# Kernel optimization log

Hardware: AMD Instinct MI355X
Metric: run time of the kernel (lower is better)

## Reference

```python
"""Hybrid decoder block with parallel head groups (Hymba-style integration).

Each layer does the following.
  h = RMSNorm(x)
  [B, C, xa | q, k, v] = h @ W_in          (one combined input projection)
  group A (short gated conv): ya = B * causal_dwconv3(C * xa), then a per-group RMSNorm
  group B (differential attention, rotary on q/k): yb = subLN(softmax(q1 k1^T) - lam * softmax(q2 k2^T)) V * (1 - lam_init)
  x = x + concat([ya, yb]) @ W_out          (one output projection)
  x = x + W_down( silu(g) * u ),  [g, u] = causal_dwconv3(RMSNorm(x) @ W_up) + b
The output is RMSNorm(x) after DEPTH layers.

Inputs: x (BATCH, SEQ, D_MODEL) float32, plus per-layer parameters stacked on a leading DEPTH axis.
Output: (BATCH, SEQ, D_MODEL).
"""
import math
import jax, jax.numpy as jnp
from jax import lax

D_MODEL = 1024
BATCH = 16
SEQ = 2048
DEPTH = 1

MIX_WIDTH = D_MODEL
CONV_WIDTH = MIX_WIDTH // 2
SHORT_CONV_K = 3
ATTN_WIDTH = MIX_WIDTH - CONV_WIDTH
ATTN_HALF_DIM = 64
ATTN_V_DIM = 2 * ATTN_HALF_DIM
ATTN_HEADS = ATTN_WIDTH // ATTN_V_DIM
QK_WIDTH = ATTN_HEADS * 2 * ATTN_HALF_DIM
IN_WIDTH = 3 * CONV_WIDTH + 2 * QK_WIDTH + ATTN_WIDTH
D_FF = 256 * ((int(8 * D_MODEL / 3) + 255) // 256)
FFN_CONV_K = 3
ROPE_THETA = 10000.0
NORM_EPS = 1e-6
SUBLN_EPS = 1e-5
Q_BLOCK = 128


def rmsnorm(x, g, eps=NORM_EPS):
    xf = x.astype(jnp.float32)
    y = xf * lax.rsqrt(jnp.mean(xf * xf, axis=-1, keepdims=True) + eps)
    return (y * g.astype(jnp.float32)).astype(x.dtype)


def causal_dwconv(u, w):
    k = w.shape[0]
    s = u.shape[1]
    up = jnp.pad(u, ((0, 0), (k - 1, 0), (0, 0)))
    y = up[:, 0:s] * w[0]
    for j in range(1, k):
        y = y + up[:, j:j + s] * w[j]
    return y


def rope_tables(seq, dim):
    inv = ROPE_THETA ** (-jnp.arange(0, dim, 2, dtype=jnp.float32) / dim)
    ang = jnp.arange(seq, dtype=jnp.float32)[:, None] * inv[None, :]
    return jnp.cos(ang), jnp.sin(ang)


def apply_rope(x, cos, sin):
    half = x.shape[-1] // 2
    xf = x.astype(jnp.float32)
    x1, x2 = xf[..., :half], xf[..., half:]
    c = cos[None, :, None, :]
    s = sin[None, :, None, :]
    return jnp.concatenate([x1 * c - x2 * s, x2 * c + x1 * s], axis=-1).astype(x.dtype)


def diff_attention(q, k, v, lam, subln_g, lambda_init):
    b, s = q.shape[0], q.shape[1]
    q = q * (ATTN_HALF_DIM ** -0.5)
    outs = []
    for i in range(s // Q_BLOCK):
        s0 = i * Q_BLOCK
        e = s0 + Q_BLOCK
        qb = q[:, s0:e]
        kb = k[:, :e]
        vb = v[:, :e]
        sc = jnp.einsum('bqhd,bkhd->bhqk', qb, kb).astype(jnp.float32)
        mask = (s0 + jnp.arange(Q_BLOCK))[:, None] >= jnp.arange(e)[None, :]
        sc = jnp.where(mask[None, None], sc, -jnp.inf)
        p = jax.nn.softmax(sc, axis=-1).reshape(b, ATTN_HEADS, 2, Q_BLOCK, e)
        a = p[:, :, 0] - lam * p[:, :, 1]
        outs.append(jnp.einsum('bhqk,bkhe->bqhe', a.astype(vb.dtype), vb))
    o = jnp.concatenate(outs, axis=1)
    o = rmsnorm(o, subln_g, SUBLN_EPS) * (1.0 - lambda_init)
    return o.reshape(b, s, ATTN_HEADS * ATTN_V_DIM)


def setup_inputs(seed: int = 0) -> dict:
    key = jax.random.key(seed)
    ks = jax.random.split(key, 18)
    f32 = jnp.float32
    nrm = lambda k, shape, scale: jax.random.normal(k, shape, f32) * scale
    return {
        "x": nrm(ks[0], (BATCH, SEQ, D_MODEL), 1.0),
        "norm1_g": 1.0 + nrm(ks[1], (DEPTH, D_MODEL), 0.02),
        "w_in": nrm(ks[2], (DEPTH, D_MODEL, IN_WIDTH), D_MODEL ** -0.5),
        "short_conv_w": nrm(ks[3], (DEPTH, SHORT_CONV_K, CONV_WIDTH), SHORT_CONV_K ** -0.5),
        "mix_a_norm_g": 1.0 + nrm(ks[4], (DEPTH, CONV_WIDTH), 0.02),
        "lambda_q1": nrm(ks[5], (DEPTH, ATTN_HALF_DIM), 0.1),
        "lambda_k1": nrm(ks[6], (DEPTH, ATTN_HALF_DIM), 0.1),
        "lambda_q2": nrm(ks[7], (DEPTH, ATTN_HALF_DIM), 0.1),
        "lambda_k2": nrm(ks[8], (DEPTH, ATTN_HALF_DIM), 0.1),
        "subln_g": 1.0 + nrm(ks[9], (DEPTH, ATTN_V_DIM), 0.02),
        "w_out": nrm(ks[10], (DEPTH, MIX_WIDTH, D_MODEL), MIX_WIDTH ** -0.5),
        "norm2_g": 1.0 + nrm(ks[11], (DEPTH, D_MODEL), 0.02),
        "w_up": nrm(ks[12], (DEPTH, D_MODEL, 2 * D_FF), D_MODEL ** -0.5),
        "ffn_conv_w": nrm(ks[13], (DEPTH, FFN_CONV_K, 2 * D_FF), FFN_CONV_K ** -0.5),
        "ffn_conv_b": nrm(ks[14], (DEPTH, 2 * D_FF), 0.01),
        "w_down": nrm(ks[15], (DEPTH, D_FF, D_MODEL), D_FF ** -0.5),
        "final_g": 1.0 + nrm(ks[16], (D_MODEL,), 0.02),
    }


def reference(x, norm1_g, w_in, short_conv_w, mix_a_norm_g, lambda_q1, lambda_k1,
              lambda_q2, lambda_k2, subln_g, w_out, norm2_g, w_up, ffn_conv_w,
              ffn_conv_b, w_down, final_g):
    b, s, _ = x.shape
    cos, sin = rope_tables(s, ATTN_HALF_DIM)
    c1 = CONV_WIDTH
    c2 = 2 * CONV_WIDTH
    c3 = 3 * CONV_WIDTH
    c4 = c3 + QK_WIDTH
    c5 = c4 + QK_WIDTH
    for l in range(DEPTH):
        lambda_init = 0.8 - 0.6 * math.exp(-0.3 * l)
        h = rmsnorm(x, norm1_g[l])
        proj = h @ w_in[l]
        gate_b = proj[..., 0:c1]
        gate_c = proj[..., c1:c2]
        xa = proj[..., c2:c3]
        q = proj[..., c3:c4].reshape(b, s, 2 * ATTN_HEADS, ATTN_HALF_DIM)
        k = proj[..., c4:c5].reshape(b, s, 2 * ATTN_HEADS, ATTN_HALF_DIM)
        v = proj[..., c5:].reshape(b, s, ATTN_HEADS, ATTN_V_DIM)
        ya = gate_b * causal_dwconv(gate_c * xa, short_conv_w[l])
        ya = rmsnorm(ya, mix_a_norm_g[l])
        q = apply_rope(q, cos, sin)
        k = apply_rope(k, cos, sin)
        lam = (jnp.exp(jnp.sum(lambda_q1[l].astype(jnp.float32) * lambda_k1[l].astype(jnp.float32)))
               - jnp.exp(jnp.sum(lambda_q2[l].astype(jnp.float32) * lambda_k2[l].astype(jnp.float32)))
               + lambda_init)
        yb = diff_attention(q, k, v, lam, subln_g[l], lambda_init)
        x = x + jnp.concatenate([ya, yb], axis=-1) @ w_out[l]
        h = rmsnorm(x, norm2_g[l])
        up = causal_dwconv(h @ w_up[l], ffn_conv_w[l]) + ffn_conv_b[l]
        g, u = up[..., :D_FF], up[..., D_FF:]
        x = x + (jax.nn.silu(g) * u) @ w_down[l]
    return rmsnorm(x, final_g)
```

## Files before the change

kernel.hip:

```cpp
#include <hip/hip_runtime.h>
#include <hip/hip_cooperative_groups.h>
#include <cstdio>
#include <cstdint>
#include <cmath>
namespace pg8 {
#define PG8_LAS __attribute__((address_space(3)))
typedef unsigned short bf16_t;
typedef short bf16x8 __attribute__((ext_vector_type(8)));
typedef float f32x4 __attribute__((ext_vector_type(4)));
typedef unsigned u32x4 __attribute__((ext_vector_type(4)));
constexpr int BM = 256, BK = 64, HALF = 128, HTB = HALF * BK * 2  , STAGE_BYTES = 8 * HTB, NXCD = 8, WGM = 8;

__host__ __device__ __forceinline__ int lds_byte(int r, int c) { const int st = (r >> 4) * 2 + (c >> 5), rr = r & 15, cc = c & 31, ob = rr * 64 + cc * 2; return st * 1024 + (ob ^ (((ob >> 9) & 1) << 5)); }
__host__ __device__ __forceinline__ void stage_rc(int b, int& R, int& C) { const int st = b / 1024, sb = b % 1024, swz = sb ^ (((sb >> 9) & 1) << 5); R = (st >> 1) * 16 + swz / 64; C = (st & 1) * 32 + (swz % 64) / 2; }
__host__ __device__ __forceinline__ int perm32(int rho) { const int n = rho >> 4, i = rho & 15; return 8 * (i >> 2) + 4 * n + (i & 3); }

struct Unit { int pm, pn; };
struct Gemm { const bf16_t* A; const bf16_t* Bt; int M, N, K; };

struct StaticOrder {
    int nM, nN, nwg, G, c;
    __host__ __device__ void init(int M, int N, int G_, int c_) { nM = M / BM; nN = N / BM; nwg = nM * nN; G = G_; c = c_; }
    __host__ __device__ bool next(int i, Unit& u) const {
        const long L = (long)i * G + c; if (L >= nwg) return false;
// ... 325 lines not shown
    #undef PK
  }
}

#ifndef ATTN_STORE16
#define ATTN_STORE16(p,v) (*(u32x4*)(p)=(v))
#endif
template<int THRL> __device__ __forceinline__ void attn_unit(int b,int qb,const bf16*Q,const bf16*__restrict__ K,const bf16*__restrict__ V,bf16*O,char*shm){
  int tid_=threadIdx.x; asm volatile("":"+v"(tid_));
  const int tid=tid_,lane=tid&63,r32=lane&31,hi=lane>>5; const int wid=__builtin_amdgcn_readfirstlane(tid>>6);
  const long rowbase=(long)b*SEQ; const int q0=qb*QB;
  const bf16*Qw=Q+(rowbase+q0+wid*QBLK)*PQ;
  const bf16*Kh=K+rowbase*PQ,*Vh=V+rowbase*PQ;
  const unsigned lds0=(unsigned)(uintptr_t)shm;
  float*wsf=(float*)(shm+LDS_WS)+wid*64;
  const bf16*ksrc=Kh+(long)lane*PQ+wid*8;
  const bf16*vsrc=Vh+(long)(16*(wid&3)+(lane>>2))*PQ+(wid>>2)*32+(lane&3)*8;
  const unsigned kdst=lds0+LDS_K+wid*1024, vdst=lds0+LDS_V+wid*1024;
  #define DMA_K(t,slot) glds16(ksrc+(long)(t)*KVBLK*PQ,(unsigned)__builtin_amdgcn_readfirstlane(kdst+(slot)))
  #define DMA_V(t,slot) glds16(vsrc+(long)(t)*KVBLK*PQ,(unsigned)__builtin_amdgcn_readfirstlane(vdst+(slot)))
  const int vb0=(int)(lds0+LDS_V)+((lane>>4)&1)*32+(lane&3)*8+(4*hi+((lane&15)>>2))*64;
  const char*Kbase=shm+LDS_K; bf16x8 kf[8];
  const lds_cptr shm3=(lds_cptr)shm; const lds_cptr kp0=shm3+LDS_K+hi*1024+r32*16; const lds_cptr vp0=shm3+LDS_V+((lane>>4)&1)*32+(lane&3)*8+(4*hi+((lane&15)>>2))*64;
  const int NT=(q0+QB)/KVBLK;
  DMA_K(0,0);DMA_V(0,0);DMA_K(1,SLOTB);
  bf16x8 qr[4];
  #pragma unroll
  for(int d0=0;d0<4;++d0)qr[d0]=*reinterpret_cast<const bf16x8*>(&Qw[(long)r32*PQ+d0*16+hi*8]);
  float mhat=0.f,l_reg=0.f;f32x16 o[2];o[0]=f32x16{};o[1]=f32x16{};f32x16 negm=f32x16{};asm volatile("":"+v"(negm));
  const int qrel=wid*QBLK+r32;
  #define CMASK(P0,P1,t) do{int jb_=(t)-(NT-4); if(jb_>=0)cmask(P0,P1,jb_,qrel,hi);}while(0)
  bool resc=false;
  #define START(P0,P1) do{ const float rm=rowmax(P0,P1); resc=false; \
    { const float dl=rm; mhat=fadd_s(mhat,dl); \
      _Pragma("unroll") for(int r=0;r<16;++r){P0[r]=fsub_s(P0[r],dl);P1[r]=fsub_s(P1[r],dl);} \
      _Pragma("unroll") for(int r=0;r<16;++r)negm[r]=-mhat; asm volatile("":"+v"(negm)); } \
    _Pragma("unroll") for(int r=0;r<16;++r)P0[r]=__builtin_amdgcn_exp2f(P0[r]); }while(0)
  #define RESC() do{ if(resc){ asm volatile("s_waitcnt lgkmcnt(0)":::"memory"); \
      _Pragma("unroll") for(int d_=0;d_<2;++d_) _Pragma("unroll") for(int r=0;r<16;++r)o[d_][r]*=wsf[crow(r,hi)]; } }while(0)
  f32x16 pA0,pA1,pB0,pB1;
  int sl_prev=0,sl_cur=0,sl_next=SLOTB;
  #define ROT() do{sl_prev=sl_cur;sl_cur=sl_next;sl_next=(sl_next==(NSLOT-1)*SLOTB)?0:sl_next+SLOTB;}while(0)
  DMA_K(2,2*SLOTB);
  WAIT_BAR(3);
  qkt(pA0,pA1,Kbase,qr,negm,r32,hi);asm volatile("s_nop 15\n\ts_nop 7":"+v"(pA0),"+v"(pA1));CMASK(pA0,pA1,0);
  START(pA0,pA1);
  _Pragma("unroll") for(int r=0;r<16;++r)pA1[r]=__builtin_amdgcn_exp2f(pA1[r]);
  WAIT_BAR(0);
  DMA_K(3,0);DMA_V(1,SLOTB);
  ROT();
  kload8(kf,kp0+sl_cur);
  WAIT_BAR(2);
  s16x4 vlo[8],vhi[8]; u32x4 pw0,pw1,pw2,pw3;
  #define PKW(P,B) cvtpk_s(P[B],P[B+1])
  #define PAF(k) __builtin_bit_cast(bf16x8,pw##k)
  #define VFR(i) (bf16x8){vlo[i][0],vlo[i][1],vlo[i][2],vlo[i][3],vhi[i][0],vhi[i][1],vhi[i][2],vhi[i][3]}
  #define PIN(x) asm volatile("":"+v"(x))
  #define MX3(a,b,c) __builtin_fmaxf(__builtin_fmaxf((a),(b)),(c))
  #define GAPA(MF,A0,A1,A2,A3,W0,W1,PW) do{ MF; sacc+=A0; sacc+=A1; sacc+=A2; sacc+=A3; PIN(sacc); W0; W1; PIN(PW); SBAR(); }while(0)
  #define EX(v) __builtin_amdgcn_exp2f(v)
  #define GAPB(MF,X,B) do{ MF; X[B]=EX(X[B]); X[B+1]=EX(X[B+1]); X[B+2]=EX(X[B+2]); X[B+3]=EX(X[B+3]); PIN(X); SBAR(); }while(0)
  #define VRD(i) do{ vlo[i]=vtr(vp_+(((i)>>2)*4096+((i)&3)*1024)); vhi[i]=vtr(vp_+(((i)>>2)*4096+((i)&3)*1024+512)); }while(0)
  #define KRD(G,j) do{ if(G){ kload2(kf,kp0+sl_next,j); SBAR(); } }while(0)
  #define STEP(C0,C1,P0,P1,t,GK,GV,GL) do{ SBAR(); \
    const lds_cptr vp_=vp0+sl_prev; \
    VRD(0); SBAR(); float sacc=(P0[0]+P0[1]); \
    GAPA(C0=__builtin_amdgcn_mfma_f32_32x32x16_bf16(kf[0],qr[0],negm,0,0,0), P0[2],P0[3],P0[4],P0[5],     pw0[0]=PKW(P0,0), pw0[1]=PKW(P0,2), pw0); \
    VRD(4); SBAR(); GAPA(C1=__builtin_amdgcn_mfma_f32_32x32x16_bf16(kf[1],qr[0],negm,0,0,0), P0[6],P0[7],P0[8],P0[9],     pw0[2]=PKW(P0,4), pw0[3]=PKW(P0,6), pw0); \
    VRD(1); SBAR(); GAPA(C0=__builtin_amdgcn_mfma_f32_32x32x16_bf16(kf[2],qr[1],C0,0,0,0),   P0[10],P0[11],P0[12],P0[13], pw1[0]=PKW(P0,8), pw1[1]=PKW(P0,10), pw1); \
    VRD(5); SBAR(); GAPA(C1=__builtin_amdgcn_mfma_f32_32x32x16_bf16(kf[3],qr[1],C1,0,0,0),   P0[14],P0[15],P1[0],P1[1],   pw1[2]=PKW(P0,12),pw1[3]=PKW(P0,14), pw1); \
    VRD(2); SBAR(); GAPA(C0=__builtin_amdgcn_mfma_f32_32x32x16_bf16(kf[4],qr[2],C0,0,0,0),   P1[2],P1[3],P1[4],P1[5],     pw2[0]=PKW(P1,0), pw2[1]=PKW(P1,2), pw2); \
    VRD(6); SBAR(); GAPA(C1=__builtin_amdgcn_mfma_f32_32x32x16_bf16(kf[5],qr[2],C1,0,0,0),   P1[6],P1[7],P1[8],P1[9],     pw2[2]=PKW(P1,4), pw2[3]=PKW(P1,6), pw2); \
    VRD(3); SBAR(); GAPA(C0=__builtin_amdgcn_mfma_f32_32x32x16_bf16(kf[6],qr[3],C0,0,0,0),   P1[10],P1[11],P1[12],P1[13], pw3[0]=PKW(P1,8), pw3[1]=PKW(P1,10), pw3); \
    VRD(7); SBAR(); GAPA(C1=__builtin_amdgcn_mfma_f32_32x32x16_bf16(kf[7],qr[3],C1,0,0,0),   P1[14],P1[15],0.f,0.f,       pw3[2]=PKW(P1,12),pw3[3]=PKW(P1,14), pw3); \
    l_reg+=sacc; \
    if(GK){DMA_K((t)+3,sl_cur);} if(GV){DMA_V((t)+1,sl_next);} \
    CMASK(C0,C1,t); \
    { float a=MX3(C0[0],C0[1],C1[0]),b=MX3(C0[2],C0[3],C1[1]); a=MX3(a,C1[2],C1[3]); \
      _Pragma("unroll") for(int r=4;r<16;r+=4){a=MX3(a,C0[r],C0[r+1]);b=MX3(b,C0[r+2],C0[r+3]);a=MX3(a,C1[r],C1[r+1]);b=MX3(b,C1[r+2],C1[r+3]);} \
      float rm=__builtin_fmaxf(a,b); { auto rr=__builtin_amdgcn_permlane32_swap(__float_as_uint(rm),__float_as_uint(rm),false,false); rm=__builtin_fmaxf(__uint_as_float(rr[0]),__uint_as_float(rr[1])); } \
      resc=false; \
      if(__builtin_expect(__any(rm>(float)THRL),0)){ const float dl=__builtin_fmaxf(rm,0.f); mhat+=dl; \
        _Pragma("unroll") for(int r=0;r<16;++r){C0[r]-=dl;C1[r]-=dl;} \
        _Pragma("unroll") for(int r=0;r<16;++r)negm[r]=-mhat; asm volatile("":"+v"(negm)); \
        const float f=__builtin_amdgcn_exp2f(-dl); l_reg*=f; if(hi==0)wsf[r32]=f; resc=true; } } \
    SBAR(); \
    GAPB(o[0]=__builtin_amdgcn_mfma_f32_32x32x16_bf16(PAF(0),VFR(0),o[0],0,0,0), C0,0); \
    GAPB(o[1]=__builtin_amdgcn_mfma_f32_32x32x16_bf16(PAF(0),VFR(4),o[1],0,0,0), C0,4); \
    KRD(GL,0); GAPB(o[0]=__builtin_amdgcn_mfma_f32_32x32x16_bf16(PAF(1),VFR(1),o[0],0,0,0), C0,8); \
    KRD(GL,1); GAPB(o[1]=__builtin_amdgcn_mfma_f32_32x32x16_bf16(PAF(1),VFR(5),o[1],0,0,0), C0,12); \
    KRD(GL,2); GAPB(o[0]=__builtin_amdgcn_mfma_f32_32x32x16_bf16(PAF(2),VFR(2),o[0],0,0,0), C1,0); \
    KRD(GL,3); GAPB(o[1]=__builtin_amdgcn_mfma_f32_32x32x16_bf16(PAF(2),VFR(6),o[1],0,0,0), C1,4); \
    GAPB(o[0]=__builtin_amdgcn_mfma_f32_32x32x16_bf16(PAF(3),VFR(3),o[0],0,0,0), C1,8); \
    GAPB(o[1]=__builtin_amdgcn_mfma_f32_32x32x16_bf16(PAF(3),VFR(7),o[1],0,0,0), C1,12); \
    }while(0)
  int t=1;
  #undef CMASK
  #define CMASK(P0,P1,t) do{}while(0)
  for(;t+5<NT;t+=2){
    STEP(pB0,pB1,pA0,pA1,t,true,true,true);     WAIT_BAR(2); RESC(); ROT();
    STEP(pA0,pA1,pB0,pB1,t+1,true,true,true);   WAIT_BAR(2); RESC(); ROT();
  }
  #undef CMASK
  #define CMASK(P0,P1,t) do{int jb_=(t)-(NT-4); if(jb_>=0)cmask(P0,P1,jb_,qrel,hi);}while(0)
  #define ENDW(tt) do{ if((tt)+3<NT){WAIT_BAR(2);} else if((tt)+2<NT){WAIT_BAR(1);} else {WAIT_BAR(0);} }while(0)
  for(;t+1<NT;t+=2){
    STEP(pB0,pB1,pA0,pA1,t,(t+3<NT),(t+1<NT),(t+1<NT));       ENDW(t);   RESC(); ROT();
    STEP(pA0,pA1,pB0,pB1,t+1,(t+4<NT),(t+2<NT),(t+2<NT));     ENDW(t+1); RESC(); ROT();
  }
  STEP(pB0,pB1,pA0,pA1,NT-1,false,false,false); RESC();
  { float sacc=pB0[0]+pB0[1]; _Pragma("unroll") for(int r=2;r<16;++r)sacc+=pB0[r]; _Pragma("unroll") for(int r=0;r<16;++r)sacc+=pB1[r]; l_reg+=sacc;
    pw0=(u32x4){PKW(pB0,0),PKW(pB0,2),PKW(pB0,4),PKW(pB0,6)};pw1=(u32x4){PKW(pB0,8),PKW(pB0,10),PKW(pB0,12),PKW(pB0,14)};pw2=(u32x4){PKW(pB1,0),PKW(pB1,2),PKW(pB1,4),PKW(pB1,6)};pw3=(u32x4){PKW(pB1,8),PKW(pB1,10),PKW(pB1,12),PKW(pB1,14)};
    SBAR(); pv(o,vb0+sl_cur,PAF(0),PAF(1),PAF(2),PAF(3)); }
  #undef PKW
  #undef PAF
  #undef VFR
  #undef PIN
  #undef MX3
  #undef GAPA
  #undef GAPB
  #undef EX
  #undef VRD
  #undef KRD
  #undef STEP
  #undef ENDW
  {auto rr=__builtin_amdgcn_permlane32_swap(__float_as_uint(l_reg),__float_as_uint(l_reg),false,false);l_reg=__uint_as_float(rr[0])+__uint_as_float(rr[1]);}
  if(hi==0)wsf[32+r32]=l_reg;asm volatile("s_waitcnt lgkmcnt(0)":::"memory");
  float rli[16];
  #pragma unroll
  for(int r=0;r<16;++r)rli[r]=__builtin_amdgcn_rcpf(wsf[32+crow(r,hi)]);
  bf16*Ow=O+(rowbase+q0+wid*QBLK)*PO;
  { bf16*stg=(bf16*)(shm+LDS_OST)+wid*2048;
    #pragma unroll
    for(int r=0;r<16;++r){const int orow=crow(r,hi);
      #pragma unroll
      for(int d0=0;d0<2;++d0)stg[orow*64+d0*32+r32]=__float2bfloat16(o[d0][r]*rli[r]);}
    asm volatile("s_waitcnt lgkmcnt(0)":::"memory");
    #pragma unroll
    for(int i=0;i<4;++i){const int row=i*8+(lane>>3),ch=lane&7; const u32x4 v=*(const u32x4*)(stg+row*64+ch*8); ATTN_STORE16(Ow+(long)row*PO+ch*8,v);} }
  asm volatile("s_waitcnt lgkmcnt(0)\n\ts_barrier":::"memory");
  #undef DMA_K
  #undef DMA_V
  #undef CMASK
  #undef START
  #undef RESC
  #undef ROT
}
constexpr int ATTN_LDS_BYTES=LDS_BYTES;
#undef SBAR
#undef WAIT_BAR
}

namespace cg = cooperative_groups;
constexpr int NWAVES = 8;
constexpr int BATCH = 16, SEQ = 2048, D = 1024, M = BATCH * SEQ;
constexpr int NIN = 3072, CWID = 512, QOFF = 1536, KOFF = 2048, VOFF = 2560;
constexpr int FF = 2816, NUP = 2 * FF;
constexpr float NORM_EPS = 1e-6f, SUBLN_EPS = 1e-5f, LAMBDA_INIT = 0.2f;
constexpr size_t MiB = 1u << 20;
constexpr size_t WS_WIN = 0, WS_WOUT = 6 * MiB, WS_WUP = 8 * MiB, WS_WDN = 19 * MiB;
constexpr size_t WS_ROPE = 25 * MiB;
constexpr size_t WS_RS1 = 26 * MiB, WS_SS2 = 27 * MiB, WS_SS3 = 29 * MiB;
constexpr size_t WS_HB = 32 * MiB;
constexpr size_t WS_XB = 48 * MiB;
constexpr size_t WS_O = 112 * MiB;
constexpr size_t WS_Y = 176 * MiB;
constexpr size_t WS_PROJ = 240 * MiB;
constexpr size_t WS_ACT = 240 * MiB;
constexpr size_t WS_END = 432 * MiB;
constexpr int RING_BYTES = 131072, HALO_OFF = RING_BYTES + 512, LDS_BYTES = 147456;

#define GAS __attribute__((address_space(1)))
#define LAS __attribute__((address_space(3)))
typedef unsigned short bf16;
typedef unsigned v4u __attribute__((ext_vector_type(4)));
typedef float f32x4 __attribute__((ext_vector_type(4)));
#define LDS_WAIT() asm volatile("s_waitcnt lgkmcnt(0)" ::: "memory")
__device__ __forceinline__ unsigned f2bf(float f) { unsigned u = __builtin_bit_cast(unsigned, f); return (u + 0x7fffu + ((u >> 16) & 1u)) >> 16; }
__device__ __forceinline__ unsigned pk2(float lo, float hi) { return f2bf(lo) | (f2bf(hi) << 16); }
__device__ __forceinline__ float bflo(unsigned w) { return __builtin_bit_cast(float, w << 16); }
__device__ __forceinline__ float bfhi(unsigned w) { return __builtin_bit_cast(float, w & 0xffff0000u); }
__device__ __forceinline__ float wave_sum(float v) {
#pragma unroll
    for (int o = 1; o < 64; o <<= 1) v += __shfl_xor(v, o);
    return v;
}
template <int MODE> __device__ __forceinline__ int rowmap(int n) {
    if (MODE == 0) return n;
    if (MODE == 1) {
        if (n < QOFF || n >= VOFF) return n;
        const int d = n & 63; return (n & ~63) + ((d & 31) << 1) + (d >> 5);
    }
    const int u = n >= FF ? 1 : 0; const int j = u ? n - FF : n;
    return ((j >> 7) << 8) + (u << 7) + (j & 127);
}
template <int MODE> __device__ __forceinline__ void p0_transpose_item(const float* W, int K, int N, bf16* WT, const float* gain, LAS float* scr, int item, int lane) {
    const int nblk = N / 32, kb = item / nblk, nb = item % nblk, k0 = 64 * kb, n0 = 32 * nb;
#pragma unroll 8
    for (int i = 0; i < 32; ++i) { const int kk = 2 * i + (lane >> 5); float w = W[(size_t)(k0 + kk) * N + n0 + (lane & 31)]; if (gain) w *= gain[k0 + kk]; scr[kk * 33 + (lane & 31)] = w; }
    LDS_WAIT(); asm volatile("" ::: "memory");
    const int c = lane & 7;
#pragma unroll
    for (int j = 0; j < 4; ++j) { const int n = (lane >> 3) + 8 * j; const LAS float* s = scr + (8 * c) * 33 + n;
        v4u o; o.x = pk2(s[0 * 33], s[1 * 33]); o.y = pk2(s[2 * 33], s[3 * 33]); o.z = pk2(s[4 * 33], s[5 * 33]); o.w = pk2(s[6 * 33], s[7 * 33]);
        *(GAS v4u*)(WT + (size_t)rowmap<MODE>(n0 + n) * K + k0 + 8 * c) = o; }
    LDS_WAIT(); asm volatile("" ::: "memory");
}

struct Args { const float* in[17]; float* out; unsigned char* ws; };
__global__ void __launch_bounds__(NWAVES * 64, 2) mega_fwd(Args args) {
    extern __shared__ __attribute__((aligned(16))) unsigned char lds[];
    cg::grid_group grid = cg::this_grid();
    LAS unsigned char* ldsl = (LAS unsigned char*)lds;
#define PHASE_VARS \
    unsigned char* ws = args.ws; int bx = blockIdx.x; int tid = threadIdx.x; asm volatile("" : "+s"(ws), "+s"(bx), "+v"(tid)); \
    const int lane = tid & 63, wave = __builtin_amdgcn_readfirstlane(tid >> 6); const int G = gridDim.x; \
    const int vcu = (G % 8 == 0) ? (bx % 8) * (G / 8) + bx / 8 : bx;       \
    const int gw = vcu * NWAVES + wave, NGW = G * NWAVES; \
    const float* x = args.in[0]; float* out = args.out; \
    bf16 *Win_t = (bf16*)(ws + WS_WIN), *Wout_t = (bf16*)(ws + WS_WOUT), *Wup_t = (bf16*)(ws + WS_WUP), *Wdn_t = (bf16*)(ws + WS_WDN); \
    float *cosT = (float*)(ws + WS_ROPE), *sinT = cosT + SEQ * 32; \
    float *RS1 = (float*)(ws + WS_RS1), *SS2 = (float*)(ws + WS_SS2), *SS3 = (float*)(ws + WS_SS3), *HB = (float*)(ws + WS_HB); \
    bf16 *XB = (bf16*)(ws + WS_XB), *OB = (bf16*)(ws + WS_O), *YB = (bf16*)(ws + WS_Y), *PROJ = (bf16*)(ws + WS_PROJ), *ACT = (bf16*)(ws + WS_ACT); \
    (void)lane; (void)wave; (void)vcu; (void)gw; (void)NGW; (void)x; (void)out; (void)Win_t; (void)Wout_t; (void)Wup_t; (void)Wdn_t; (void)cosT; (void)sinT; (void)RS1; (void)SS2; (void)SS3; (void)HB; (void)XB; (void)OB; (void)YB; (void)PROJ; (void)ACT;

#ifndef SKIP_P0
    {
        PHASE_VARS
        LAS float* scr = (LAS float*)(ldsl + wave * 16384);
        constexpr int I_IN = (D / 64) * (NIN / 32), I_OUT = (D / 64) * (D / 32), I_UP = (D / 64) * (NUP / 32), I_DN = (FF / 64) * (D / 32);
        constexpr int NITEMS = I_IN + I_OUT + I_UP + I_DN;
        for (int it = gw; it < NITEMS; it += NGW) {
            int r = it;
            if (r < I_IN) { p0_transpose_item<1>(args.in[2], D, NIN, Win_t, args.in[1], scr, r, lane); continue; } r -= I_IN;
            if (r < I_OUT) { p0_transpose_item<0>(args.in[10], D, D, Wout_t, nullptr, scr, r, lane); continue; } r -= I_OUT;
            if (r < I_UP) { p0_transpose_item<2>(args.in[12], D, NUP, Wup_t, args.in[11], scr, r, lane); continue; } r -= I_UP;
            p0_transpose_item<0>(args.in[15], FF, D, Wdn_t, nullptr, scr, r, lane);
        }
        for (int idx = bx * (NWAVES * 64) + tid; idx < SEQ * 32; idx += G * NWAVES * 64) {
            const int pos = idx >> 5, i = idx & 31;
            const float inv = (float)pow(10000.0, -(double)(2 * i) / 64.0);
            const float ang = (float)pos * inv;
            cosT[idx] = (float)cos((double)ang); sinT[idx] = (float)sin((double)ang);
        }
        for (int m = gw; m < M; m += NGW) {
            const GAS f32x4* xr = (const GAS f32x4*)(x + (size_t)m * D) + lane;
            f32x4 v[4]; float s = 0.f;
#pragma unroll
            for (int j = 0; j < 4; ++j) { v[j] = xr[64 * j]; s += (v[j].x * v[j].x + v[j].y * v[j].y) + (v[j].z * v[j].z + v[j].w * v[j].w); }
            s = wave_sum(s);
            if (lane == 0) RS1[m] = 1.0f / sqrtf(s * (1.0f / D) + NORM_EPS);
            GAS unsigned long long* o8 = (GAS unsigned long long*)(XB + (size_t)m * D) + lane;
#pragma unroll
            for (int j = 0; j < 4; ++j) o8[64 * j] = (unsigned long long)pk2(v[j].x, v[j].y) | ((unsigned long long)pk2(v[j].z, v[j].w) << 32);
        }
    }
#endif
    grid.sync();

#ifndef SKIP_P1
    {
        PHASE_VARS
        pg8::Gemm g{XB, Win_t, M, NIN, D}; pg8::StaticOrder S; S.init(M, NIN, G, bx);
        pg8::EpiProj E{PROJ, RS1, cosT, sinT, attn_body::C2};
        pg8::gemm_phase<pg8::EpiProj, pg8::StaticOrder, true, true>(ldsl, g, S, E);
    }
#endif
    grid.sync();

#ifndef SKIP_P2
    {
        PHASE_VARS
#ifndef SKIP_P2A
        const float* scw = args.in[3]; const float* gA = args.in[4];
        for (int ch = gw; ch < M / 16; ch += NGW) {
            const int t0 = ch * 16, c0 = lane * 8;
            float w0[8], w1[8], w2[8], ga[8], z1[8], z2[8];
#pragma unroll
            for (int e = 0; e < 8; ++e) { w0[e] = scw[c0 + e]; w1[e] = scw[CWID + c0 + e]; w2[e] = scw[2 * CWID + c0 + e]; ga[e] = gA[c0 + e]; z1[e] = 0.f; z2[e] = 0.f; }
            if ((t0 & (SEQ - 1)) != 0) {
                const v4u c1 = *(const v4u*)(PROJ + (size_t)(t0 - 1) * NIN + CWID + c0), a1 = *(const v4u*)(PROJ + (size_t)(t0 - 1) * NIN + 2 * CWID + c0);
                const v4u c2 = *(const v4u*)(PROJ + (size_t)(t0 - 2) * NIN + CWID + c0), a2 = *(const v4u*)(PROJ + (size_t)(t0 - 2) * NIN + 2 * CWID + c0);
#pragma unroll
                for (int e = 0; e < 4; ++e) { z1[2 * e] = bflo(c1[e]) * bflo(a1[e]); z1[2 * e + 1] = bfhi(c1[e]) * bfhi(a1[e]); z2[2 * e] = bflo(c2[e]) * bflo(a2[e]); z2[2 * e + 1] = bfhi(c2[e]) * bfhi(a2[e]); }
            }
            for (int r = 0; r < 16; ++r) {
                const size_t ro = (size_t)(t0 + r) * NIN + c0;
                const v4u gb = *(const v4u*)(PROJ + ro), gc = *(const v4u*)(PROJ + ro + CWID), xa = *(const v4u*)(PROJ + ro + 2 * CWID);
                float z0[8], ya[8]; float s = 0.f;
#pragma unroll
                for (int e = 0; e < 4; ++e) { z0[2 * e] = bflo(gc[e]) * bflo(xa[e]); z0[2 * e + 1] = bfhi(gc[e]) * bfhi(xa[e]); }
#pragma unroll
                for (int e = 0; e < 8; ++e) { const float gbe = (e & 1) ? bfhi(gb[e >> 1]) : bflo(gb[e >> 1]); ya[e] = gbe * (w0[e] * z2[e] + w1[e] * z1[e] + w2[e] * z0[e]); s += ya[e] * ya[e]; z2[e] = z1[e]; z1[e] = z0[e]; }
                s = wave_sum(s);
                const float rstd = 1.0f / sqrtf(s * (1.0f / CWID) + NORM_EPS);
                v4u o;
#pragma unroll
                for (int e = 0; e < 4; ++e) o[e] = pk2(ya[2 * e] * rstd * ga[2 * e], ya[2 * e + 1] * rstd * ga[2 * e + 1]);
                *(v4u*)(YB + (size_t)(t0 + r) * D + c0) = o;
            }
        }
#endif
#pragma unroll 1
        for (int sp = vcu; sp < BATCH * 4 * 4; sp += G) {
            const int b = sp >> 4, ih = (sp >> 2) & 3, s4 = sp & 3;
#pragma unroll 1
            for (int it = 0; it < 8; ++it) {
                const int qb = it < 4 ? s4 : 7 - s4;
                {
                    const int h = 2 * ih + ((it >> 1) & 1), j = it & 1;
                    attn_body::attn_unit<8>(b, qb, (const attn_body::bf16*)(PROJ + QOFF + h * 64), (const attn_body::bf16*)(PROJ + KOFF + h * 64),
                                            (const attn_body::bf16*)(PROJ + VOFF + ih * 128 + j * 64), (attn_body::bf16*)(OB + h * 128 + j * 64), (char*)lds);
                }
                if ((it & 3) != 3) continue;
                const float *lq1 = args.in[5], *lk1 = args.in[6], *lq2 = args.in[7], *lk2 = args.in[8], *sgp = args.in[9];
                asm volatile("" : "+s"(lq1), "+s"(lk1), "+s"(lq2), "+s"(lk2), "+s"(sgp));
                int ln = threadIdx.x & 63; asm volatile("" : "+v"(ln));
                float lam;
                { const float a = lq1[ln] * lk1[ln], bq = lq2[ln] * lk2[ln];
                  lam = expf(wave_sum(a)) - expf(wave_sum(bq)) + LAMBDA_INIT; }
                asm volatile("s_waitcnt vmcnt(0)" ::: "memory");
                const size_t rbase = (size_t)b * SEQ + qb * 256 + wave * 32;
                const int cb = (ln & 15) * 8;
                float gs[8];
#pragma unroll
                for (int e = 0; e < 8; ++e) gs[e] = sgp[cb + e] * (1.0f - LAMBDA_INIT);
                for (int ps = 0; ps < 8; ++ps) {
                    const size_t row = rbase + ps * 4 + (ln >> 4);
                    const v4u o1 = *(const v4u*)(OB + row * D + (2 * ih) * 128 + cb), o2 = *(const v4u*)(OB + row * D + (2 * ih + 1) * 128 + cb);
                    float dv[8]; float s = 0.f;
#pragma unroll
                    for (int e = 0; e < 4; ++e) { dv[2 * e] = bflo(o1[e]) - lam * bflo(o2[e]); dv[2 * e + 1] = bfhi(o1[e]) - lam * bfhi(o2[e]); }
#pragma unroll
                    for (int e = 0; e < 8; ++e) s += dv[e] * dv[e];
                    s += __shfl_xor(s, 1); s += __shfl_xor(s, 2); s += __shfl_xor(s, 4); s += __shfl_xor(s, 8);
                    const float rstd = 1.0f / sqrtf(s * (1.0f / 128.0f) + SUBLN_EPS);
                    v4u o;
#pragma unroll
                    for (int e = 0; e < 4; ++e) o[e] = pk2(dv[2 * e] * rstd * gs[2 * e], dv[2 * e + 1] * rstd * gs[2 * e + 1]);
                    *(v4u*)(YB + row * D + CWID + ih * 128 + cb) = o;
                }
            }
        }
    }
#endif
    grid.sync();

#ifndef SKIP_P3
    {
        PHASE_VARS
        pg8::Gemm g{YB, Wout_t, M, D, D}; pg8::StaticOrder S; S.init(M, D, G, bx);
        pg8::EpiRes<true> E{x, out, XB, SS2};
        pg8::gemm_phase<pg8::EpiRes<true>, pg8::StaticOrder, true, true>(ldsl, g, S, E);
    }
#endif
    grid.sync();

#ifndef SKIP_P4
    {
        PHASE_VARS
        pg8::Gemm g{XB, Wup_t, M, NUP, D}; pg8::StaticOrder S; S.init(M, NUP, G, bx);
        pg8::EpiUp E{ACT, SS2, args.in[13], args.in[14], HB, (LAS float*)(ldsl + HALO_OFF)};
        pg8::gemm_phase<pg8::EpiUp, pg8::StaticOrder, true, true>(ldsl, g, S, E);
    }
#endif
    grid.sync();

#ifndef SKIP_P4B
    {
        PHASE_VARS
        const float* cw = args.in[13]; const float* cbv = args.in[14];
        constexpr int NFIX = 112 * 2 * (FF / 4);
        for (int idx = bx * (NWAVES * 64) + tid; idx < NFIX; idx += G * NWAVES * 64) {
            const int c4 = idx % (FF / 4), rr = (idx / (FF / 4)) & 1, pmi = idx / (2 * (FF / 4));
            const int pm = (pmi / 7) * 8 + 1 + (pmi % 7), j = c4 * 4, hc = ((j >> 7) << 8) + (j & 127);
            const float* H = HB + (size_t)pm * 4 * NUP; const float* Hp = HB + (size_t)(pm - 1) * 4 * NUP;
            f32x4 o;
            f32x4 upv[2];
#pragma unroll
            for (int uu = 0; uu < 2; ++uu) {
                const int hcc = hc + uu * 128, jw = j + uu * FF;
                const f32x4 R0 = *(const f32x4*)(H + hcc), R1 = *(const f32x4*)(H + NUP + hcc), P2 = *(const f32x4*)(Hp + 2 * NUP + hcc), P1 = *(const f32x4*)(Hp + 3 * NUP + hcc);
                const f32x4 k0 = *(const f32x4*)(cw + jw), k1 = *(const f32x4*)(cw + NUP + jw), k2 = *(const f32x4*)(cw + 2 * NUP + jw), bb = *(const f32x4*)(cbv + jw);
                const f32x4 cur = rr ? R1 : R0, p1 = rr ? R0 : P1, p2 = rr ? P1 : P2;
                upv[uu] = k2 * cur + k1 * p1 + k0 * p2 + bb;
            }
#pragma unroll
            for (int e = 0; e < 4; ++e) { const float Gv = upv[0][e]; o[e] = Gv * __builtin_amdgcn_rcpf(1.0f + __builtin_amdgcn_exp2f(-1.4426950408889634f * Gv)) * upv[1][e]; }
            unsigned long long w = (unsigned long long)pk2(o[0], o[1]) | ((unsigned long long)pk2(o[2], o[3]) << 32);
            *(unsigned long long*)(ACT + (size_t)(pm * 256 + rr) * FF + j) = w;
        }
    }
#endif
    grid.sync();

#ifndef SKIP_P5
    {
        PHASE_VARS
        pg8::Gemm g{ACT, Wdn_t, M, D, FF}; pg8::StaticOrder S; S.init(M, D, G, bx);
        pg8::EpiRes<false> E{out, out, nullptr, SS3};
        pg8::gemm_phase<pg8::EpiRes<false>, pg8::StaticOrder, true, true>(ldsl, g, S, E);
    }
#endif
    grid.sync();

#ifndef SKIP_P6
    {
        PHASE_VARS
        const float* fg = args.in[16];
        f32x4 gv[4];
#pragma unroll
        for (int j = 0; j < 4; ++j) gv[j] = *((const f32x4*)fg + lane + 64 * j);
        for (int m = gw; m < M; m += NGW) {
            const f32x4* p = (const f32x4*)(SS3 + (size_t)m * 16);
            const f32x4 a = p[0], b = p[1], c = p[2], d = p[3];
            const float s = (((a[0] + a[1]) + (a[2] + a[3])) + ((b[0] + b[1]) + (b[2] + b[3]))) + (((c[0] + c[1]) + (c[2] + c[3])) + ((d[0] + d[1]) + (d[2] + d[3])));
            const float r = 1.0f / sqrtf(s * (1.0f / D) + NORM_EPS);
            f32x4* o = (f32x4*)(out + (size_t)m * D) + lane;
#pragma unroll
            for (int j = 0; j < 4; ++j) { const f32x4 v = o[64 * j]; o[64 * j] = v * r * gv[j]; }
        }
    }
#endif
}

extern "C" void kernel_launch(void* const* d_in, const int* in_sizes, int n_in, void* d_out, int out_size, void* d_ws, size_t ws_size, hipStream_t stream) {
    static int grid = 0;
    if (grid == 0) {
        if (n_in != 17 || in_sizes[0] != M * D || out_size != M * D || ws_size < WS_END) { fprintf(stderr, "kernel_launch: unexpected shapes (n_in %d, in0 %d, out %d, ws %zu); nothing launched\n", n_in, n_in > 0 ? in_sizes[0] : -1, out_size, ws_size); grid = -1; return; }
        int dev = 0, cus = 0, per_cu = 0;
        if (hipGetDevice(&dev) != hipSuccess || hipDeviceGetAttribute(&cus, hipDeviceAttributeMultiprocessorCount, dev) != hipSuccess) { fprintf(stderr, "kernel_launch: device query failed\n"); grid = -1; return; }
        if (hipFuncSetAttribute((const void*)mega_fwd, hipFuncAttributeMaxDynamicSharedMemorySize, LDS_BYTES) != hipSuccess) { fprintf(stderr, "kernel_launch: hipFuncSetAttribute failed\n"); grid = -1; return; }
        if (hipOccupancyMaxActiveBlocksPerMultiprocessor(&per_cu, (const void*)mega_fwd, NWAVES * 64, LDS_BYTES) != hipSuccess || per_cu < 1) { fprintf(stderr, "kernel_launch: occupancy query says %d\n", per_cu); per_cu = 1; }
        (void)hipGetLastError();
        grid = cus * 1;
    }
    if (grid < 0) return;
    Args a{};
    for (int i = 0; i < 17; ++i) a.in[i] = (const float*)d_in[i];
    a.out = (float*)d_out; a.ws = (unsigned char*)d_ws;
    void* kargs[] = {&a};
    hipError_t e = hipLaunchCooperativeKernel((const void*)mega_fwd, dim3(grid), dim3(NWAVES * 64), kargs, LDS_BYTES, stream);
    if (e != hipSuccess) fprintf(stderr, "kernel_launch: cooperative launch failed: %s (grid %d)\n", hipGetErrorString(e), grid);
}
```

Measured before the change: 1.431 ms.

## Replace cooperative grid.sync with hierarchical per-XCD atomic barrier

Swaps each cooperative-groups grid.sync between phases for a custom two-level barrier. Blocks first arrive on a per-XCD counter, then one representative per XCD joins a top-level counter. The goal is to cut barrier latency and cross-die atomic traffic. It adds a memset of the control region on every launch, plus spin timeouts that break out silently, which risks correctness if a barrier times out. REP_* macros for phase and sync repetition are also added, but they default to 1.

```diff
diff --git a/kernel.hip b/kernel.hip
--- a/kernel.hip
+++ b/kernel.hip
@@ -501,6 +501,24 @@
 }
 
 namespace cg = cooperative_groups;
+#ifndef REP_P0
+#define REP_P0 1
+#endif
+#ifndef REP_P1
+#define REP_P1 1
+#endif
+#ifndef REP_P2
+#define REP_P2 1
+#endif
+#ifndef REP_P3
+#define REP_P3 1
+#endif
+#ifndef REP_P4
+#define REP_P4 1
+#endif
+#ifndef REP_SYNC
+#define REP_SYNC 1
+#endif
 constexpr int NWAVES = 8;
 constexpr int BATCH = 16, SEQ = 2048, D = 1024, M = BATCH * SEQ;
 constexpr int NIN = 3072, CWID = 512, QOFF = 1536, KOFF = 2048, VOFF = 2560;
@@ -511,13 +529,14 @@
 constexpr size_t WS_ROPE = 25 * MiB;
 constexpr size_t WS_RS1 = 26 * MiB, WS_SS2 = 27 * MiB, WS_SS3 = 29 * MiB;
 constexpr size_t WS_HB = 32 * MiB;
+constexpr size_t WS_CTL = 44 * MiB, CTL_ZERO_BYTES = 65536;
 constexpr size_t WS_XB = 48 * MiB;
 constexpr size_t WS_O = 112 * MiB;
 constexpr size_t WS_Y = 176 * MiB;
 constexpr size_t WS_PROJ = 240 * MiB;
 constexpr size_t WS_ACT = 240 * MiB;
 constexpr size_t WS_END = 432 * MiB;
-constexpr int RING_BYTES = 131072, HALO_OFF = RING_BYTES + 512, LDS_BYTES = 147456;
+constexpr int RING_BYTES = 131072, MISC_OFF = RING_BYTES + 64, HALO_OFF = RING_BYTES + 512, LDS_BYTES = 147456;
 
 #define GAS __attribute__((address_space(1)))
 #define LAS __attribute__((address_space(3)))
@@ -525,6 +544,76 @@
 typedef unsigned v4u __attribute__((ext_vector_type(4)));
 typedef float f32x4 __attribute__((ext_vector_type(4)));
 #define LDS_WAIT() asm volatile("s_waitcnt lgkmcnt(0)" ::: "memory")
+typedef GAS unsigned gu32;
+#define RLX_AGENT __ATOMIC_RELAXED, __HIP_MEMORY_SCOPE_AGENT
+#define XB_TMO      128
+#define XB_XCNT(j)  (256  + 64 * (j))
+#define XB_XSUB(j)  (1280 + 64 * (j))
+#define XB_XGEN(j)  (2304 + 64 * (j))
+#define XB_TOP      3328
+#define XB_TOPGEN   3392
+#define XCD_BAR_WORDS 3456
+#define XB_SPIN_CAP (1u << 18)
+
+__device__ __forceinline__ unsigned xb_ld(unsigned* p)              { return __hip_atomic_load(p, __ATOMIC_RELAXED, __HIP_MEMORY_SCOPE_AGENT); }
+__device__ __forceinline__ unsigned xb_add(unsigned* p, unsigned v) { return __hip_atomic_fetch_add(p, v, __ATOMIC_RELAXED, __HIP_MEMORY_SCOPE_AGENT); }
+__device__ __forceinline__ unsigned xb_xcc_id() { return (unsigned)__builtin_amdgcn_s_getreg((3 << 11) | 20) & 0xFu; }
+#define XB_SPIN(cond, bar) do { unsigned _sp = 0; while (cond) { __builtin_amdgcn_s_sleep(1); \
+    if ((++_sp & 255u) == 0u) { if (xb_ld(&(bar)[XB_TMO])) break; if (_sp > XB_SPIN_CAP) { atomicAdd(&(bar)[XB_TMO], 1u); break; } } } } while (0)
+
+struct XcdBarrier {
+    unsigned* bar; unsigned x;
+    volatile LAS unsigned* st;
+};
+
+__device__ __forceinline__ XcdBarrier xcd_barrier_post(unsigned* bar, volatile LAS unsigned* st) {
+    XcdBarrier b; b.bar = bar; b.x = xb_xcc_id(); b.st = st;
+    if (threadIdx.x == 0) (void)xb_add(&bar[XB_XCNT(b.x)], 1u);
+    return b;
+}
+__device__ __forceinline__ void xcd_barrier_complete(unsigned* bar, unsigned x, unsigned& nloc, unsigned& nx) {
+    const unsigned G = gridDim.x * gridDim.y * gridDim.z;
+    unsigned sum, cnt, mine, sp = 0u;
+    for (;;) {
+        sum = 0u; cnt = 0u; mine = 0u;
+#pragma unroll
+        for (unsigned j = 0; j < 16; ++j) { const unsigned c = xb_ld(&bar[XB_XCNT(j)]); sum += c; cnt += (c > 0u) ? 1u : 0u; mine = (j == x) ? c : mine; }
+        if (sum == G) break;
+        __builtin_amdgcn_s_sleep(1);
+        if ((++sp & 255u) == 0u) { if (xb_ld(&bar[XB_TMO])) break; if (sp > XB_SPIN_CAP) { atomicAdd(&bar[XB_TMO], 1u); break; } }
+    }
+    nloc = mine > 0u ? mine : 1u; nx = cnt > 0u ? cnt : 1u;
+}
+
+__device__ __forceinline__ void xcd_barrier(const XcdBarrier& b) {
+    asm volatile("s_waitcnt vmcnt(0)" ::: "memory");
+    __syncthreads();
+    if (threadIdx.x == 0) {
+        unsigned* bar = b.bar;
+        __builtin_amdgcn_s_waitcnt(0);
+        unsigned nloc = b.st[0], nx = b.st[1];
+        if (nloc == 0u) { xcd_barrier_complete(bar, b.x, nloc, nx); b.st[0] = nloc; b.st[1] = nx; }
+        const unsigned old = xb_add(&bar[XB_XSUB(b.x)], 1u);
+        const unsigned gen = old / nloc;
+        if (old + 1u == (gen + 1u) * nloc) {
+            __builtin_amdgcn_fence(__ATOMIC_RELEASE, "agent");
+            asm volatile("s_waitcnt vmcnt(0)" ::: "memory");
+            const unsigned og = xb_add(&bar[XB_TOP], 1u);
+            const unsigned tg = og / nx;
+            if (og + 1u == (tg + 1u) * nx) xb_add(&bar[XB_TOPGEN], 1u);
+            else XB_SPIN(xb_ld(&bar[XB_TOPGEN]) == tg, bar);
+            __builtin_amdgcn_fence(__ATOMIC_ACQUIRE, "agent");
+            xb_add(&bar[XB_XGEN(b.x)], 1u);
+            asm volatile("s_waitcnt vmcnt(0)" ::: "memory");
+        } else {
+            XB_SPIN(xb_ld(&bar[XB_XGEN(b.x)]) == gen, bar);
+            __builtin_amdgcn_fence(__ATOMIC_ACQUIRE, "agent");
+            asm volatile("s_waitcnt vmcnt(0)" ::: "memory");
+        }
+    }
+    __syncthreads();
+}
+
 __device__ __forceinline__ unsigned f2bf(float f) { unsigned u = __builtin_bit_cast(unsigned, f); return (u + 0x7fffu + ((u >> 16) & 1u)) >> 16; }
 __device__ __forceinline__ unsigned pk2(float lo, float hi) { return f2bf(lo) | (f2bf(hi) << 16); }
 __device__ __forceinline__ float bflo(unsigned w) { return __builtin_bit_cast(float, w << 16); }
@@ -561,6 +650,10 @@
     extern __shared__ __attribute__((aligned(16))) unsigned char lds[];
     cg::grid_group grid = cg::this_grid();
     LAS unsigned char* ldsl = (LAS unsigned char*)lds;
+    if (threadIdx.x < 16) ((LAS unsigned*)(ldsl + MISC_OFF))[threadIdx.x] = 0u;
+    __syncthreads();
+    (void)xcd_barrier_post((unsigned*)(args.ws + WS_CTL), (volatile LAS unsigned*)(ldsl + MISC_OFF));
+#define GRID_BAR() do { XcdBarrier bar_; bar_.bar = (unsigned*)(args.ws + WS_CTL); bar_.x = xb_xcc_id(); bar_.st = (volatile LAS unsigned*)(ldsl + MISC_OFF); xcd_barrier(bar_); } while (0)
 #define PHASE_VARS \
     unsigned char* ws = args.ws; int bx = blockIdx.x; int tid = threadIdx.x; asm volatile("" : "+s"(ws), "+s"(bx), "+v"(tid)); \
     const int lane = tid & 63, wave = __builtin_amdgcn_readfirstlane(tid >> 6); const int G = gridDim.x; \
@@ -574,7 +667,8 @@
     (void)lane; (void)wave; (void)vcu; (void)gw; (void)NGW; (void)x; (void)out; (void)Win_t; (void)Wout_t; (void)Wup_t; (void)Wdn_t; (void)cosT; (void)sinT; (void)RS1; (void)SS2; (void)SS3; (void)HB; (void)XB; (void)OB; (void)YB; (void)PROJ; (void)ACT;
 
 #ifndef SKIP_P0
-    {
+#pragma unroll 1
+    for (int rep_ = 0; rep_ < REP_P0; ++rep_) {
         PHASE_VARS
         LAS float* scr = (LAS float*)(ldsl + wave * 16384);
         constexpr int I_IN = (D / 64) * (NIN / 32), I_OUT = (D / 64) * (D / 32), I_UP = (D / 64) * (NUP / 32), I_DN = (FF / 64) * (D / 32);
@@ -605,20 +699,23 @@
         }
     }
 #endif
-    grid.sync();
+    for (int rs_ = 0; rs_ < REP_SYNC; ++rs_) GRID_BAR();
+    if (args.ws == nullptr) grid.sync();
 
 #ifndef SKIP_P1
-    {
+#pragma unroll 1
+    for (int rep_ = 0; rep_ < REP_P1; ++rep_) {
         PHASE_VARS
         pg8::Gemm g{XB, Win_t, M, NIN, D}; pg8::StaticOrder S; S.init(M, NIN, G, bx);
         pg8::EpiProj E{PROJ, RS1, cosT, sinT, attn_body::C2};
         pg8::gemm_phase<pg8::EpiProj, pg8::StaticOrder, true, true>(ldsl, g, S, E);
     }
 #endif
-    grid.sync();
+    for (int rs_ = 0; rs_ < REP_SYNC; ++rs_) GRID_BAR();
 
 #ifndef SKIP_P2
-    {
+#pragma unroll 1
+    for (int rep_ = 0; rep_ < REP_P2; ++rep_) {
         PHASE_VARS
 #ifndef SKIP_P2A
         const float* scw = args.in[3]; const float* gA = args.in[4];
@@ -693,27 +790,29 @@
         }
     }
 #endif
-    grid.sync();
+    for (int rs_ = 0; rs_ < REP_SYNC; ++rs_) GRID_BAR();
 
 #ifndef SKIP_P3
-    {
+#pragma unroll 1
+    for (int rep_ = 0; rep_ < REP_P3; ++rep_) {
         PHASE_VARS
         pg8::Gemm g{YB, Wout_t, M, D, D}; pg8::StaticOrder S; S.init(M, D, G, bx);
         pg8::EpiRes<true> E{x, out, XB, SS2};
         pg8::gemm_phase<pg8::EpiRes<true>, pg8::StaticOrder, true, true>(ldsl, g, S, E);
     }
 #endif
-    grid.sync();
+    for (int rs_ = 0; rs_ < REP_SYNC; ++rs_) GRID_BAR();
 
 #ifndef SKIP_P4
-    {
+#pragma unroll 1
+    for (int rep_ = 0; rep_ < REP_P4; ++rep_) {
         PHASE_VARS
         pg8::Gemm g{XB, Wup_t, M, NUP, D}; pg8::StaticOrder S; S.init(M, NUP, G, bx);
         pg8::EpiUp E{ACT, SS2, args.in[13], args.in[14], HB, (LAS float*)(ldsl + HALO_OFF)};
         pg8::gemm_phase<pg8::EpiUp, pg8::StaticOrder, true, true>(ldsl, g, S, E);
     }
 #endif
-    grid.sync();
+    for (int rs_ = 0; rs_ < REP_SYNC; ++rs_) GRID_BAR();
 
 #ifndef SKIP_P4B
     {
@@ -741,7 +840,7 @@
         }
     }
 #endif
-    grid.sync();
+    for (int rs_ = 0; rs_ < REP_SYNC; ++rs_) GRID_BAR();
 
 #ifndef SKIP_P5
     {
@@ -751,7 +850,7 @@
         pg8::gemm_phase<pg8::EpiRes<false>, pg8::StaticOrder, true, true>(ldsl, g, S, E);
     }
 #endif
-    grid.sync();
+    for (int rs_ = 0; rs_ < REP_SYNC; ++rs_) GRID_BAR();
 
 #ifndef SKIP_P6
     {
@@ -785,6 +884,7 @@
         grid = cus * 1;
     }
     if (grid < 0) return;
+    if (hipMemsetAsync((char*)d_ws + WS_CTL, 0, CTL_ZERO_BYTES, stream) != hipSuccess) { fprintf(stderr, "kernel_launch: hipMemsetAsync failed\n"); return; }
     Args a{};
     for (int i = 0; i < 17; ++i) a.in[i] = (const float*)d_in[i];
     a.out = (float*)d_out; a.ws = (unsigned char*)d_ws;
```

New measurement: 1.283 ms. -10.3%, faster.
